# Kernel tuning notes

Hardware: AMD Instinct MI355X
Metric: run time of the kernel (lower is better)

Reference implementation:

```python
"""Hybrid decoder layer: macaron half-step SwiGLU -> parallel head-group token mixing
(differential attention with ALiBi | stick-breaking attention) -> macaron half-step SwiGLU.
Every sub-layer uses sandwich RMSNorm and adaLN shift/scale/gate from a per-sequence vector c.

Inputs:  x (BATCH, SEQ, D_MODEL) float32, c (BATCH, D_MODEL) float32, per-layer parameters
         stacked over a leading DEPTH axis.
Output:  (BATCH, SEQ, D_MODEL)
"""
import jax, jax.numpy as jnp
from jax import lax
import numpy as np

D_MODEL = 1024
BATCH = 4
SEQ = 8192
DEPTH = 1

HEAD_DIM = 64
DIFF_HEADS = 4
DIFF_V_DIM = 2 * HEAD_DIM
SB_HEADS = 8
D_DIFF = DIFF_HEADS * DIFF_V_DIM
D_SB = SB_HEADS * HEAD_DIM
D_MIX = D_DIFF + D_SB
D_FF = 2816
BLOCK_Q = 128
N_MOD = 9
RMS_EPS = 1e-6
FFN_RES_WEIGHT = 0.5
MIX_RES_WEIGHT = 1.0


def rms_norm(x, gain):
    xf = x.astype(jnp.float32)
    y = xf * lax.rsqrt(jnp.mean(xf * xf, axis=-1, keepdims=True) + RMS_EPS)
    return (y * gain.astype(jnp.float32)).astype(x.dtype)


def swiglu(h, w_gate, w_up, w_down):
    return (jax.nn.silu(h @ w_gate) * (h @ w_up)) @ w_down


def sandwich(x, f, g_pre, g_post, shift, scale, gate, res_w):
    h = rms_norm(x, g_pre) * (1.0 + scale[:, None, :]) + shift[:, None, :]
    y = rms_norm(f(h), g_post)
    return x + res_w * gate[:, None, :] * y


def alibi_slopes(n):
    return 2.0 ** (-8.0 * jnp.arange(1, n + 1, dtype=jnp.float32) / n)


def hybrid_mixer(h, w_in, w_out, lam_q1, lam_k1, lam_q2, lam_k2, diff_subln, sb_beta, lambda_init):
    B, S, _ = h.shape
    nb = S // BLOCK_Q
    scale = 1.0 / np.sqrt(HEAD_DIM).astype(np.float32)
    proj = h @ w_in
    dq, dk, dv, sq, sk, sv = jnp.split(proj, 6, axis=-1)
    dq = dq.reshape(B, S, DIFF_HEADS, 2, HEAD_DIM)
    dk = dk.reshape(B, S, DIFF_HEADS, 2, HEAD_DIM)
    dv = dv.reshape(B, S, DIFF_HEADS, DIFF_V_DIM)
    sq = sq.reshape(B, S, SB_HEADS, HEAD_DIM)
    sk = sk.reshape(B, S, SB_HEADS, HEAD_DIM)
    sv = sv.reshape(B, S, SB_HEADS, HEAD_DIM)

    f32 = jnp.float32
    lam = (jnp.exp(jnp.sum(lam_q1.astype(f32) * lam_k1.astype(f32)))
           - jnp.exp(jnp.sum(lam_q2.astype(f32) * lam_k2.astype(f32))) + lambda_init)
    slopes = alibi_slopes(DIFF_HEADS)
    key_pos = jnp.arange(S)

    dq_blk = dq.reshape(B, nb, BLOCK_Q, DIFF_HEADS, 2, HEAD_DIM).transpose(1, 0, 2, 3, 4, 5)
    sq_blk = sq.reshape(B, nb, BLOCK_Q, SB_HEADS, HEAD_DIM).transpose(1, 0, 2, 3, 4)

    def block(args):
        i, q_d, q_s = args
        q_pos = i * BLOCK_Q + jnp.arange(BLOCK_Q)
        dist = q_pos[:, None] - key_pos[None, :]
        s_d = jnp.einsum('bqhcd,bkhcd->bhcqk', q_d, dk).astype(f32) * scale
        s_d = s_d - slopes[None, :, None, None, None] * dist.astype(f32)
        s_d = jnp.where(dist >= 0, s_d, -jnp.inf)
        p = jax.nn.softmax(s_d, axis=-1)
        w_diff = p[:, :, 0] - lam * p[:, :, 1]
        o_d = jnp.einsum('bhqk,bkhe->bqhe', w_diff.astype(dv.dtype), dv)
        z = jnp.einsum('bqhd,bkhd->bhqk', q_s, sk).astype(f32) * scale
        strict = dist > 0
        log_beta = jax.nn.log_sigmoid(z)
        log_1m = jnp.where(strict, jax.nn.log_sigmoid(-z), 0.0)
        suffix = lax.cumsum(log_1m, axis=3, reverse=True) - log_1m
        att = jnp.where(strict, jnp.exp(log_beta + suffix), 0.0)
        o_s = jnp.einsum('bhqk,bkhd->bqhd', att.astype(sv.dtype), sv)
        return o_d, o_s

    o_d, o_s = lax.map(block, (jnp.arange(nb), dq_blk, sq_blk))
    o_d = o_d.transpose(1, 0, 2, 3, 4).reshape(B, S, DIFF_HEADS, DIFF_V_DIM)
    o_s = o_s.transpose(1, 0, 2, 3, 4).reshape(B, S, D_SB)
    o_d = (rms_norm(o_d, diff_subln) * (1.0 - lambda_init)).reshape(B, S, D_DIFF)
    o_s = rms_norm(o_s, sb_beta)
    return jnp.concatenate([o_d, o_s], axis=-1) @ w_out


def setup_inputs(seed: int = 0) -> dict:
    key = jax.random.key(seed)
    ks = jax.random.split(key, 24)
    f32 = jnp.float32
    nrm = lambda k, shape, s: jax.random.normal(k, shape, f32) * s
    gain = lambda k, n: 1.0 + nrm(k, (DEPTH, n), 0.02)
    D = D_MODEL
    return {
        "x": nrm(ks[0], (BATCH, SEQ, D), 1.0),
        "c": nrm(ks[1], (BATCH, D), 1.0),
        "w_ada": nrm(ks[2], (DEPTH, D, N_MOD * D), 0.5 * D ** -0.5),
        "b_ada": nrm(ks[3], (DEPTH, N_MOD * D), 0.01),
        "ffn1_g_pre": gain(ks[4], D),
        "ffn1_g_post": gain(ks[5], D),
        "ffn1_w_gate": nrm(ks[6], (DEPTH, D, D_FF), D ** -0.5),
        "ffn1_w_up": nrm(ks[7], (DEPTH, D, D_FF), D ** -0.5),
        "ffn1_w_down": nrm(ks[8], (DEPTH, D_FF, D), D_FF ** -0.5),
        "mix_g_pre": gain(ks[9], D),
        "mix_g_post": gain(ks[10], D),
        "w_in": nrm(ks[11], (DEPTH, D, 3 * D_MIX), D ** -0.5),
        "w_out": nrm(ks[12], (DEPTH, D_MIX, D), D_MIX ** -0.5),
        "lam_q1": nrm(ks[13], (DEPTH, HEAD_DIM), 0.1),
        "lam_k1": nrm(ks[14], (DEPTH, HEAD_DIM), 0.1),
        "lam_q2": nrm(ks[15], (DEPTH, HEAD_DIM), 0.1),
        "lam_k2": nrm(ks[16], (DEPTH, HEAD_DIM), 0.1),
        "diff_subln": gain(ks[17], DIFF_V_DIM),
        "sb_beta": gain(ks[18], D_SB),
        "ffn2_g_pre": gain(ks[19], D),
        "ffn2_g_post": gain(ks[20], D),
        "ffn2_w_gate": nrm(ks[21], (DEPTH, D, D_FF), D ** -0.5),
        "ffn2_w_up": nrm(ks[22], (DEPTH, D, D_FF), D ** -0.5),
        "ffn2_w_down": nrm(ks[23], (DEPTH, D_FF, D), D_FF ** -0.5),
    }


def reference(x, c, w_ada, b_ada, ffn1_g_pre, ffn1_g_post, ffn1_w_gate, ffn1_w_up, ffn1_w_down,
              mix_g_pre, mix_g_post, w_in, w_out, lam_q1, lam_k1, lam_q2, lam_k2, diff_subln, sb_beta,
              ffn2_g_pre, ffn2_g_post, ffn2_w_gate, ffn2_w_up, ffn2_w_down):
    for l in range(DEPTH):
        lambda_init = 0.8 - 0.6 * float(np.exp(-0.3 * l))
        mod = jax.nn.silu(c) @ w_ada[l] + b_ada[l]
        (sh1, sc1, g1, sh2, sc2, g2, sh3, sc3, g3) = jnp.split(mod, N_MOD, axis=-1)
        x = sandwich(x, lambda h: swiglu(h, ffn1_w_gate[l], ffn1_w_up[l], ffn1_w_down[l]),
                     ffn1_g_pre[l], ffn1_g_post[l], sh1, sc1, g1, FFN_RES_WEIGHT)
        x = sandwich(x, lambda h: hybrid_mixer(h, w_in[l], w_out[l], lam_q1[l], lam_k1[l], lam_q2[l],
                                               lam_k2[l], diff_subln[l], sb_beta[l], lambda_init),
                     mix_g_pre[l], mix_g_post[l], sh2, sc2, g2, MIX_RES_WEIGHT)
        x = sandwich(x, lambda h: swiglu(h, ffn2_w_gate[l], ffn2_w_up[l], ffn2_w_down[l]),
                     ffn2_g_pre[l], ffn2_g_post[l], sh3, sc3, g3, FFN_RES_WEIGHT)
    return x
```

## Files before the change

kernel.hip:

```cpp
#include <hip/hip_runtime.h>
#include <hip/hip_cooperative_groups.h>
#include <cstdio>
#include <cstdint>
#include <cmath>
namespace cg = cooperative_groups;
namespace pg8 {
#define PG8_LAS __attribute__((address_space(3)))
typedef unsigned short bf16_t;
typedef short bf16x8 __attribute__((ext_vector_type(8)));
typedef float f32x4 __attribute__((ext_vector_type(4)));
typedef unsigned u32x4 __attribute__((ext_vector_type(4)));
constexpr int BM = 256, BK = 64, HALF = 128, HTB = HALF * BK * 2  , STAGE_BYTES = 8 * HTB, NXCD = 8, WGM = 8;

__host__ __device__ __forceinline__ int lds_byte(int r, int c) { const int st = (r >> 4) * 2 + (c >> 5), rr = r & 15, cc = c & 31, ob = rr * 64 + cc * 2; return st * 1024 + (ob ^ (((ob >> 9) & 1) << 5)); }
__host__ __device__ __forceinline__ void stage_rc(int b, int& R, int& C) { const int st = b / 1024, sb = b % 1024, swz = sb ^ (((sb >> 9) & 1) << 5); R = (st >> 1) * 16 + swz / 64; C = (st & 1) * 32 + (swz % 64) / 2; }
__host__ __device__ __forceinline__ int perm32(int rho) { const int n = rho >> 4, i = rho & 15; return 8 * (i >> 2) + 4 * n + (i & 3); }

struct Unit { int pm, pn; };
struct Gemm { const bf16_t* A; const bf16_t* Bt; int M, N, K; };

struct StaticOrder {
    int nM, nN, nwg, G, c, wgm, rev;
    __host__ __device__ void init(int M, int N, int G_, int c_, int wgm_ = WGM, int rev_ = 0) { nM = M / BM; nN = N / BM; nwg = nM * nN; G = G_; c = c_; wgm = wgm_; rev = rev_; }
    __host__ __device__ bool next(int i, Unit& u) const {
// ... 408 lines not shown
                for (int r = 0; r < 16; ++r) {
                    float a0 = __builtin_amdgcn_exp2f(p0[r]), a1 = __builtin_amdgcn_exp2f(p1[r]);
                    if (diag) { if (!(k0 + crow(r, hi) < t)) a0 = 0.f; if (!(k0 + 32 + crow(r, hi) < t)) a1 = 0.f; }
                    p0[r] = a0; p1[r] = a1;
                }
                ts = xhalf_sum(ts);
                carry += ts;
                pf0 = pack8(p0, 0); pf1 = pack8(p0, 8); pf2 = pack8(p1, 0); pf3 = pack8(p1, 8);
                wdone = __all(carry < THR) != 0;
            }
#pragma unroll
            for (int d = 0; d < NDB; ++d) {
                const LAS unsigned char* vb = sb + KBUFB + d * 32 * KSTR + koff;
                const bf16x8 v0 = *(const LAS bf16x8*)(vb), v1 = *(const LAS bf16x8*)(vb + 32), v2 = *(const LAS bf16x8*)(vb + 64), v3 = *(const LAS bf16x8*)(vb + 96);
                o[d] = MFMA32(v0, pf0, o[d]); o[d] = MFMA32(v1, pf1, o[d]); o[d] = MFMA32(v2, pf2, o[d]); o[d] = MFMA32(v3, pf3, o[d]);
            }
        }
        if (hasn) ATT_STORE(hh ^ 1, hh ^ 1);
        if (lane == 0) flags[hh * 8 + wid] = wdone ? 1u : 0u;
        __syncthreads();
        if (!hasn) { fin = true; break; }
        { const unsigned f = flags[hh * 8 + (lane & 7)]; if (__all(f != 0u)) { fin = true; break; } }
        --kt;
      }
      if (fin) break;
    }
#undef ATT_LOAD
#undef ATT_STORE
    if (MODE == 0) {
        const float inv = 1.0f / xhalf_sum(lrun);
        bf16* op = (bf16*)Of + (rowbase + t) * 1024 + ocol + 4 * hi;
#pragma unroll
        for (int d = 0; d < NDB; ++d)
#pragma unroll
            for (int g = 0; g < 4; ++g) { u32x2 w; w.x = pk_bf16(o[d][4 * g] * inv, o[d][4 * g + 1] * inv); w.y = pk_bf16(o[d][4 * g + 2] * inv, o[d][4 * g + 3] * inv); *(GAS u32x2*)(op + 32 * d + 8 * g) = w; }
    } else {
        bf16* op = Ob + (rowbase + t) * 512 + ocol + 4 * hi;
#pragma unroll
        for (int d = 0; d < NDB; ++d)
#pragma unroll
            for (int g = 0; g < 4; ++g) { u32x2 w; w.x = pk_bf16(o[d][4 * g], o[d][4 * g + 1]); w.y = pk_bf16(o[d][4 * g + 2], o[d][4 * g + 3]); *(GAS u32x2*)(op + 32 * d + 8 * g) = w; }
    }
}
#undef MFMA32
}

#define XB_TMO      128
#define XB_XCNT(j)  (256  + 64 * (j))
#define XB_XSUB(j)  (1280 + 64 * (j))
#define XB_XGEN(j)  (2304 + 64 * (j))
#define XB_TOP      3328
#define XB_TOPGEN   3392
#define XCD_BAR_WORDS 3456
#define XB_SPIN_CAP (1u << 18)

__device__ __forceinline__ unsigned xb_ld(unsigned* p)              { return __hip_atomic_load(p, __ATOMIC_RELAXED, __HIP_MEMORY_SCOPE_AGENT); }
__device__ __forceinline__ unsigned xb_add(unsigned* p, unsigned v) { return __hip_atomic_fetch_add(p, v, __ATOMIC_RELAXED, __HIP_MEMORY_SCOPE_AGENT); }
__device__ __forceinline__ unsigned xb_xcc_id() { return (unsigned)__builtin_amdgcn_s_getreg((3 << 11) | 20) & 0xFu; }
#define XB_SPIN(cond, bar) do { unsigned _sp = 0; while (cond) { __builtin_amdgcn_s_sleep(1); \
    if ((++_sp & 255u) == 0u) { if (xb_ld(&(bar)[XB_TMO])) break; if (_sp > XB_SPIN_CAP) { atomicAdd(&(bar)[XB_TMO], 1u); break; } } } } while (0)

struct XcdBarrier {
    unsigned* bar; unsigned x;
    volatile LAS unsigned* st;
};

__device__ __forceinline__ XcdBarrier xcd_barrier_post(unsigned* bar, volatile LAS unsigned* st) {
    XcdBarrier b; b.bar = bar; b.x = xb_xcc_id(); b.st = st;
    if (threadIdx.x == 0) (void)xb_add(&bar[XB_XCNT(b.x)], 1u);
    return b;
}
__device__ __forceinline__ void xcd_barrier_complete(unsigned* bar, unsigned x, unsigned& nloc, unsigned& nx) {
    const unsigned G = gridDim.x * gridDim.y * gridDim.z;
    unsigned sum, cnt, mine, sp = 0u;
    for (;;) {
        sum = 0u; cnt = 0u; mine = 0u;
#pragma unroll
        for (unsigned j = 0; j < 16; ++j) { const unsigned c = xb_ld(&bar[XB_XCNT(j)]); sum += c; cnt += (c > 0u) ? 1u : 0u; mine = (j == x) ? c : mine; }
        if (sum == G) break;
        __builtin_amdgcn_s_sleep(1);
        if ((++sp & 255u) == 0u) { if (xb_ld(&bar[XB_TMO])) break; if (sp > XB_SPIN_CAP) { atomicAdd(&bar[XB_TMO], 1u); break; } }
    }
    nloc = mine > 0u ? mine : 1u; nx = cnt > 0u ? cnt : 1u;
}

__device__ __forceinline__ void xcd_barrier(const XcdBarrier& b) {
    asm volatile("s_waitcnt vmcnt(0)" ::: "memory");
    __syncthreads();
    if (threadIdx.x == 0) {
        unsigned* bar = b.bar;
        __builtin_amdgcn_s_waitcnt(0);
        unsigned nloc = b.st[0], nx = b.st[1];
        if (nloc == 0u) { xcd_barrier_complete(bar, b.x, nloc, nx); b.st[0] = nloc; b.st[1] = nx; }
        const unsigned old = xb_add(&bar[XB_XSUB(b.x)], 1u);
        const unsigned gen = old / nloc;
        if (old + 1u == (gen + 1u) * nloc) {
            __builtin_amdgcn_fence(__ATOMIC_RELEASE, "agent");
            asm volatile("s_waitcnt vmcnt(0)" ::: "memory");
            const unsigned og = xb_add(&bar[XB_TOP], 1u);
            const unsigned tg = og / nx;
            if (og + 1u == (tg + 1u) * nx) xb_add(&bar[XB_TOPGEN], 1u);
            else XB_SPIN(xb_ld(&bar[XB_TOPGEN]) == tg, bar);
            __builtin_amdgcn_fence(__ATOMIC_ACQUIRE, "agent");
            xb_add(&bar[XB_XGEN(b.x)], 1u);
            asm volatile("s_waitcnt vmcnt(0)" ::: "memory");
        } else {
            XB_SPIN(xb_ld(&bar[XB_XGEN(b.x)]) == gen, bar);
            __builtin_amdgcn_fence(__ATOMIC_ACQUIRE, "agent");
            asm volatile("s_waitcnt vmcnt(0)" ::: "memory");
        }
    }
    __syncthreads();
}

#ifndef WGM_GU
#define WGM_GU 4
#endif
#ifndef WGM_N1K
#define WGM_N1K 4
#endif
#ifndef WGM_IN
#define WGM_IN 4
#endif
#ifndef PHASE_MASK
#define PHASE_MASK 0xFFFF
#endif
#define PH(n) (((PHASE_MASK) >> (n)) & 1)
#ifndef DUP_MASK
#define DUP_MASK 0
#endif
#ifndef ATT_DUP
#define ATT_DUP 0
#endif
#define REP(n) for (int rep_ = 0; rep_ < 1 + (((DUP_MASK) >> (n)) & 1); ++rep_)
#ifndef ATT_PASS_MASK
#define ATT_PASS_MASK 3
#endif
struct Args { const float* in[24]; float* out; unsigned char* ws; };

__device__ __forceinline__ void transpose_item(const float* __restrict__ W, int K, int N, bf16* __restrict__ WT, int mode, LAS float* scr, int item, int lane) {
    const int nblk = N / 32, kb = item / nblk, nb = item % nblk, k0 = 64 * kb, n0 = 32 * nb;
#pragma unroll
    for (int i = 0; i < 8; ++i) { const int kk = 8 * i + (lane >> 3), nq = 4 * (lane & 7);
        const f32x4 v = __builtin_nontemporal_load((const GAS f32x4*)(W + (size_t)(k0 + kk) * N + n0 + nq)); LAS float* d = scr + kk * 33 + nq; d[0] = v.x; d[1] = v.y; d[2] = v.z; d[3] = v.w; }
    asm volatile("s_waitcnt lgkmcnt(0)" ::: "memory");
    const int c = lane & 7;
#pragma unroll
    for (int j = 0; j < 4; ++j) { const int n = (lane >> 3) + 8 * j; const LAS float* s = scr + (8 * c) * 33 + n;
        u32x4 o; o.x = pk_bf16(s[0 * 33], s[1 * 33]); o.y = pk_bf16(s[2 * 33], s[3 * 33]); o.z = pk_bf16(s[4 * 33], s[5 * 33]); o.w = pk_bf16(s[6 * 33], s[7 * 33]);
        const int ng = n0 + n; const int nr = (mode == 0) ? ng : (256 * (ng >> 7) + (ng & 127) + (mode == 2 ? 128 : 0));
        *(GAS u32x4*)(WT + (size_t)nr * K + k0 + 8 * c) = o; }
    asm volatile("s_waitcnt lgkmcnt(0)" ::: "memory");
}

template <bool HAS_F, bool HAS_H, bool XIN_B = false, bool XOUT_B = false>
__device__ __forceinline__ void rowpass(const void* xin_, const bf16* __restrict__ Fb, void* xout_, bf16* __restrict__ H,
                                        const float* __restrict__ gpost, const float* __restrict__ modp, int gi  , float resw,
                                        const float* __restrict__ gpre, int sci, int shi, int gw, int lane) {
    constexpr int RPW = M / 2048;
    const int row_lo = gw * RPW; const int b = row_lo / SEQ;
    const float* mb = modp + (size_t)b * (NMOD * DM);
    f32x4 Cg[4], A[4], Sh[4];
#pragma unroll
    for (int j = 0; j < 4; ++j) { const int col = 256 * j + 4 * lane;
        if (HAS_F) { const f32x4 g = *(const GAS f32x4*)(mb + gi * DM + col), gp = *(const GAS f32x4*)(gpost + col); Cg[j] = g * gp * resw; }
        if (HAS_H) { const f32x4 s = *(const GAS f32x4*)(mb + sci * DM + col), gp = *(const GAS f32x4*)(gpre + col); A[j] = gp * (s + 1.0f); Sh[j] = *(const GAS f32x4*)(mb + shi * DM + col); } }
    const float* xin = (const float*)xin_; const bf16* xinb = (const bf16*)xin_; float* xout = (float*)xout_; bf16* xoutb = (bf16*)xout_;
#define RP_LDX(dst, r, j) do { if (XIN_B) { const u32x2 w_ = __builtin_nontemporal_load((const GAS u32x2*)(xinb + (size_t)(r) * DM + 256 * (j) + 4 * lane)); \
        dst = (f32x4){__uint_as_float(w_.x << 16), __uint_as_float(w_.x & 0xffff0000u), __uint_as_float(w_.y << 16), __uint_as_float(w_.y & 0xffff0000u)}; } \
      else dst = __builtin_nontemporal_load((const GAS f32x4*)(xin + (size_t)(r) * DM + 256 * (j) + 4 * lane)); } while (0)
    f32x4 xn[4]; u32x2 fn[4];
#pragma unroll
    for (int j = 0; j < 4; ++j) { RP_LDX(xn[j], row_lo, j); if (HAS_F) fn[j] = __builtin_nontemporal_load((const GAS u32x2*)(Fb + (size_t)row_lo * DM + 256 * j + 4 * lane)); }
    for (int row = row_lo; row < row_lo + RPW; ++row) {
        f32x4 x[4]; u32x2 fwv[4];
#pragma unroll
        for (int j = 0; j < 4; ++j) { x[j] = xn[j]; if (HAS_F) fwv[j] = fn[j]; }
        { const int rn = (row + 1 < row_lo + RPW) ? row + 1 : row;
#pragma unroll
          for (int j = 0; j < 4; ++j) { RP_LDX(xn[j], rn, j); if (HAS_F) fn[j] = __builtin_nontemporal_load((const GAS u32x2*)(Fb + (size_t)rn * DM + 256 * j + 4 * lane)); } }
        if (HAS_F) {
            f32x4 f[4]; float ss = 0.f;
#pragma unroll
            for (int j = 0; j < 4; ++j) { const u32x2 fw = fwv[j];
                f[j] = (f32x4){__uint_as_float(fw.x << 16), __uint_as_float(fw.x & 0xffff0000u), __uint_as_float(fw.y << 16), __uint_as_float(fw.y & 0xffff0000u)}; ss += (f[j].x * f[j].x + f[j].y * f[j].y) + (f[j].z * f[j].z + f[j].w * f[j].w); }
            const float rstd = 1.0f / sqrtf(wave_sum(ss) * (1.0f / DM) + RMS_EPS);
#pragma unroll
            for (int j = 0; j < 4; ++j) { x[j] = x[j] + f[j] * rstd * Cg[j];
                if (XOUT_B) { u32x2 w; w.x = pk_bf16(x[j].x, x[j].y); w.y = pk_bf16(x[j].z, x[j].w); *(GAS u32x2*)(xoutb + (size_t)row * DM + 256 * j + 4 * lane) = w;
                    x[j] = (f32x4){__uint_as_float(w.x << 16), __uint_as_float(w.x & 0xffff0000u), __uint_as_float(w.y << 16), __uint_as_float(w.y & 0xffff0000u)}; }
                else __builtin_nontemporal_store(x[j], (GAS f32x4*)(xout + (size_t)row * DM + 256 * j + 4 * lane)); }
        }
        if (HAS_H) {
            float ss = 0.f;
#pragma unroll
            for (int j = 0; j < 4; ++j) ss += (x[j].x * x[j].x + x[j].y * x[j].y) + (x[j].z * x[j].z + x[j].w * x[j].w);
            const float rstd = 1.0f / sqrtf(wave_sum(ss) * (1.0f / DM) + RMS_EPS);
#pragma unroll
            for (int j = 0; j < 4; ++j) { const f32x4 h = x[j] * rstd * A[j] + Sh[j]; u32x2 w; w.x = pk_bf16(h.x, h.y); w.y = pk_bf16(h.z, h.w);
                *(GAS u32x2*)(H + (size_t)row * DM + 256 * j + 4 * lane) = w; }
        }
    }
}
#undef RP_LDX

__device__ __forceinline__ void rowpass_attn(const float* __restrict__ Od, const bf16* __restrict__ Os, bf16* __restrict__ H, const float* __restrict__ subln,
                                             const float* __restrict__ sbeta, float lam, int gw, int lane) {
    constexpr int RPW = M / 2048;
    const int hd = lane >> 4, e0 = 8 * (lane & 15);
    const f32x4 sl0 = *(const GAS f32x4*)(subln + e0), sl1 = *(const GAS f32x4*)(subln + e0 + 4);
    const f32x4 be0 = *(const GAS f32x4*)(sbeta + 8 * lane), be1 = *(const GAS f32x4*)(sbeta + 8 * lane + 4);
#define RA_UNPK(W_, V_) do { V_[0] = __uint_as_float(W_.x << 16); V_[1] = __uint_as_float(W_.x & 0xffff0000u); V_[2] = __uint_as_float(W_.y << 16); V_[3] = __uint_as_float(W_.y & 0xffff0000u); \
        V_[4] = __uint_as_float(W_.z << 16); V_[5] = __uint_as_float(W_.z & 0xffff0000u); V_[6] = __uint_as_float(W_.w << 16); V_[7] = __uint_as_float(W_.w & 0xffff0000u); } while (0)
    const int row_lo = gw * RPW;
    u32x4 n0 = __builtin_nontemporal_load((const GAS u32x4*)((const bf16*)Od + (size_t)row_lo * 1024 + hd * 256 + e0)), n1 = __builtin_nontemporal_load((const GAS u32x4*)((const bf16*)Od + (size_t)row_lo * 1024 + hd * 256 + 128 + e0));
    u32x4 ns = __builtin_nontemporal_load((const GAS u32x4*)(Os + (size_t)row_lo * 512 + 8 * lane));
    for (int row = row_lo; row < row_lo + RPW; ++row) {
        const u32x4 w0 = n0, w1 = n1, ws = ns;
        { const int rn = (row + 1 < row_lo + RPW) ? row + 1 : row;
          n0 = __builtin_nontemporal_load((const GAS u32x4*)((const bf16*)Od + (size_t)rn * 1024 + hd * 256 + e0)); n1 = __builtin_nontemporal_load((const GAS u32x4*)((const bf16*)Od + (size_t)rn * 1024 + hd * 256 + 128 + e0));
          ns = __builtin_nontemporal_load((const GAS u32x4*)(Os + (size_t)rn * 512 + 8 * lane)); }
        float a0[8], a1[8], v[8], sv[8];
        RA_UNPK(w0, a0); RA_UNPK(w1, a1); RA_UNPK(ws, sv);
        float ss = 0.f, s2 = 0.f;
#pragma unroll
        for (int i = 0; i < 8; ++i) { v[i] = a0[i] - a1[i] * lam; ss += v[i] * v[i]; s2 += sv[i] * sv[i]; }
        ss = row16_sum(ss);
        const float rstd = 0.8f / sqrtf(ss * (1.0f / 128.0f) + RMS_EPS);
        u32x4 od; od.x = pk_bf16(v[0] * rstd * sl0.x, v[1] * rstd * sl0.y); od.y = pk_bf16(v[2] * rstd * sl0.z, v[3] * rstd * sl0.w);
        od.z = pk_bf16(v[4] * rstd * sl1.x, v[5] * rstd * sl1.y); od.w = pk_bf16(v[6] * rstd * sl1.z, v[7] * rstd * sl1.w);
        *(GAS u32x4*)(H + (size_t)row * 1024 + hd * 128 + e0) = od;
        const float rstd2 = 1.0f / sqrtf(wave_sum(s2) * (1.0f / 512.0f) + RMS_EPS);
        u32x4 o; o.x = pk_bf16(sv[0] * rstd2 * be0.x, sv[1] * rstd2 * be0.y); o.y = pk_bf16(sv[2] * rstd2 * be0.z, sv[3] * rstd2 * be0.w);
        o.z = pk_bf16(sv[4] * rstd2 * be1.x, sv[5] * rstd2 * be1.y); o.w = pk_bf16(sv[6] * rstd2 * be1.z, sv[7] * rstd2 * be1.w);
        *(GAS u32x4*)(H + (size_t)row * 1024 + 512 + 8 * lane) = o;
    }
#undef RA_UNPK
}

#define KAS __attribute__((address_space(4)))
__device__ __forceinline__ const float* karg(int i) { const KAS char* ka = (const KAS char*)__builtin_amdgcn_kernarg_segment_ptr(); return (const float*)(*(const volatile KAS unsigned long long*)(ka + 8 * i)); }
#define AIN(i) karg(i)
__device__ __forceinline__ int fresh_tid() { int t = threadIdx.x; asm volatile("" : "+v"(t)); return t; }
__global__ void __launch_bounds__(512) fwd_megakernel(Args args) {
    extern __shared__ __attribute__((aligned(16))) unsigned char lds_raw[];
    cg::grid_group grid = cg::this_grid();
    LAS unsigned char* lds = (LAS unsigned char*)lds_raw;
    const int wave = __builtin_amdgcn_readfirstlane((int)threadIdx.x >> 6);
#define tid (fresh_tid())
#define lane (fresh_tid() & 63)
    const int G = gridDim.x, bx = blockIdx.x;
    const int vcu = (G % 8 == 0) ? (bx % 8) * (G / 8) + bx / 8 : bx;
    const int gw = vcu * 8 + wave, NGW = G * 8;
    unsigned* ctlw = (unsigned*)((unsigned char*)karg(25) + WS_CTLW);
    volatile LAS unsigned* MISC = (volatile LAS unsigned*)(lds + GEMM_LDS);
    if (tid < 64) MISC[tid] = 0u;
    __syncthreads();
    XcdBarrier bar = xcd_barrier_post(ctlw, MISC + 8);
#define WSP(off) ((unsigned char*)karg(25) + (off))
#define ctl ((float*)WSP(WS_CTL))
#define modp (((float*)WSP(WS_CTL)) + 1024)
#define out ((float*)karg(24))
#define Wgu1 ((bf16*)WSP(WS_WGU1))
#define Wd1 ((bf16*)WSP(WS_WD1))
#define Win ((bf16*)WSP(WS_WIN))
#define Wout ((bf16*)WSP(WS_WOUT))
#define Wgu2 ((bf16*)WSP(WS_WGU2))
#define Wd2 ((bf16*)WSP(WS_WD2))
#define H ((bf16*)WSP(WS_H))
#define F ((float*)WSP(WS_F))
#define ACT ((bf16*)WSP(WS_ACT))
#define QK ((bf16*)WSP(WS_ACT))
#define VtD ((bf16*)WSP(WS_VTD))
#define VtS ((bf16*)WSP(WS_VTS))
#define Osb ((bf16*)WSP(WS_OSB))
#define XB ((bf16*)WSP(WS_XB))
    if (PH(0)) REP(0) {
        if (bx < 144) {
            LAS float* sc = (LAS float*)lds;
            LAS float* red = sc + 4096;
            const float* c = AIN(1);
            for (int i = tid; i < 4096; i += 512) { const float v = c[i]; sc[i] = v / (1.0f + __expf(-v)); }
            __syncthreads();
            const int col = bx * 64 + (tid & 63), kg = tid >> 6;
            const float* wp = AIN(2) + (size_t)(kg * 128) * (NMOD * DM) + col;
            float a0 = 0.f, a1 = 0.f, a2 = 0.f, a3 = 0.f;
#pragma unroll 8
            for (int k = 0; k < 128; ++k) { const float w = __builtin_nontemporal_load((const GAS float*)wp + (size_t)k * (NMOD * DM)); const int kk = kg * 128 + k;
                a0 += sc[kk] * w; a1 += sc[1024 + kk] * w; a2 += sc[2048 + kk] * w; a3 += sc[3072 + kk] * w; }
            red[(kg * 4 + 0) * 64 + (tid & 63)] = a0; red[(kg * 4 + 1) * 64 + (tid & 63)] = a1; red[(kg * 4 + 2) * 64 + (tid & 63)] = a2; red[(kg * 4 + 3) * 64 + (tid & 63)] = a3;
            __syncthreads();
            if (tid < 256) { const int b = tid >> 6, cc = tid & 63; float s = 0.f;
#pragma unroll
                for (int g = 0; g < 8; ++g) s += red[(g * 4 + b) * 64 + cc];
                modp[(size_t)b * (NMOD * DM) + bx * 64 + cc] = s + AIN(3)[bx * 64 + cc]; }
            __syncthreads();
        }
        if (bx == G - 1 && wave == 0) {
            const float s1 = wave_sum(AIN(13)[lane] * AIN(14)[lane]), s2 = wave_sum(AIN(15)[lane] * AIN(16)[lane]);
            if (lane == 0) ctl[0] = __expf(s1) - __expf(s2) + 0.2f;
        }
        LAS float* scr = (LAS float*)(lds + wave * 16384);
        constexpr int I_G = (DM / 64) * (DFF / 32), I_D = (DFF / 64) * (DM / 32), I_IN = (DM / 64) * (3 * DM / 32), I_OUT = (DM / 64) * (DM / 32);
        constexpr int NITEMS = 6 * I_G + I_IN + I_OUT;
        static_assert(I_G == I_D, "item counts");
        for (int itx = gw; itx < NITEMS; itx += NGW) {
            int r = itx;
            if (r < I_G) { transpose_item(AIN(6), DM, DFF, Wgu1, 1, scr, r, lane); continue; } r -= I_G;
            if (r < I_G) { transpose_item(AIN(7), DM, DFF, Wgu1, 2, scr, r, lane); continue; } r -= I_G;
            if (r < I_D) { transpose_item(AIN(8), DFF, DM, Wd1, 0, scr, r, lane); continue; } r -= I_D;
            if (r < I_G) { transpose_item(AIN(21), DM, DFF, Wgu2, 1, scr, r, lane); continue; } r -= I_G;
            if (r < I_G) { transpose_item(AIN(22), DM, DFF, Wgu2, 2, scr, r, lane); continue; } r -= I_G;
            if (r < I_D) { transpose_item(AIN(23), DFF, DM, Wd2, 0, scr, r, lane); continue; } r -= I_D;
            if (r < I_IN) { transpose_item(AIN(11), DM, 3 * DM, Win, 0, scr, r, lane); continue; } r -= I_IN;
            transpose_item(AIN(12), DM, DM, Wout, 0, scr, r, lane);
        }
    }
    if (G == 0x7ffffff0) grid.sync();
    xcd_barrier(bar);
#ifdef EXTRA_SYNCS
    for (int es = 0; es < EXTRA_SYNCS; ++es) xcd_barrier(bar);
#endif
    if (PH(1)) REP(1) rowpass<false, true>(AIN(0), nullptr, nullptr, H, nullptr, modp, 0, 0.f, AIN(4), 1, 0, gw, lane);
    xcd_barrier(bar);
    if (PH(2)) REP(2) { pg8::Gemm g{H, Wgu1, M, 2 * DFF, DM}; pg8::StaticOrder S; S.init(M, 2 * DFF, G, bx, WGM_GU); pg8::EpiSwiglu E{ACT, DFF};
      pg8::gemm_phase<pg8::EpiSwiglu, pg8::StaticOrder, true, true>(lds, g, S, E); }
    xcd_barrier(bar);
    if (PH(3)) REP(3) { pg8::Gemm g{ACT, Wd1, M, DM, DFF}; pg8::StaticOrder S; S.init(M, DM, G, bx, WGM_N1K, 1); pg8::EpiBf16Out E{(bf16*)F, DM};
      pg8::gemm_phase<pg8::EpiBf16Out, pg8::StaticOrder, true, true>(lds, g, S, E); }
    xcd_barrier(bar);
    if (PH(4)) REP(4) rowpass<true, true, false, true>(AIN(0), (const bf16*)F, XB, H, AIN(5), modp, 2, 0.5f, AIN(9), 4, 3, gw, lane);
    xcd_barrier(bar);
    if (PH(5)) REP(5) { pg8::Gemm g{H, Win, M, 3 * DM, DM}; pg8::StaticOrder S; S.init(M, 3 * DM, G, bx, WGM_IN); pg8::EpiProj E{QK, VtD, VtS, C2, SEQ, ctlw + CW_KINF};
      pg8::gemm_phase<pg8::EpiProj, pg8::StaticOrder, true, true>(lds, g, S, E); }
    xcd_barrier(bar);
    if (PH(6)) {
        const unsigned* kinfw = ctlw + CW_KINF;
        LAS unsigned* uslot = (LAS unsigned*)(lds + att::FLAG_OFF + 128);
        const unsigned myx = xb_xcc_id() & 7u;
        for (int qi = 0; qi < 8; ++qi) {
            const unsigned xq = (myx + (unsigned)qi) & 7u;
            unsigned* qctr = ctlw + CW_QUEUE + 64 * xq;
            for (;;) {
                if (tid == 0) *uslot = atomicAdd(qctr, 1u);
                __syncthreads();
                const unsigned u = *uslot;
                __syncthreads();
                if (u >= 128u) break;
                const int h = 3 - (int)(u >> 5), qb = 31 - (int)(u & 31), b = (int)(xq >> 1), vh = 2 * h + (int)(xq & 1);
                const float slope2 = 1.4426950408889634f * exp2f(-2.0f * (float)(h + 1));
                const float kinfa = __uint_as_float(kinfw[(b * 8 + vh) * 2]), kinfb = __uint_as_float(kinfw[(b * 8 + vh) * 2 + 1]);
                att::attn_unit<0, 128>(lds, QK, vh * 64, 512 + vh * 64, VtD + ((size_t)(b * 512 + h * 128)) * SEQ, (size_t)b * SEQ, qb, slope2, kinfa, kinfb, F, nullptr, vh * 128);
            }
        }
        {
            unsigned* qctr = ctlw + CW_QUEUE + 64 * 8;
            for (;;) {
                if (tid == 0) *uslot = atomicAdd(qctr, 1u);
                __syncthreads();
                const unsigned u = *uslot;
                __syncthreads();
                if (u >= 1024u) break;
                const int v = (int)u, qb = 31 - (v >> 5), b = (v & 31) >> 3, h = v & 7;
                att::attn_unit<1, 64>(lds, QK, 1024 + h * 64, 1536 + h * 64, VtS + ((size_t)(b * 512 + h * 64)) * SEQ, (size_t)b * SEQ, qb, 0.f, 0.f, 0.f, nullptr, Osb, h * 64);
            }
        }
    }
    xcd_barrier(bar);
    if (PH(7)) REP(7) rowpass_attn(F, Osb, H, AIN(17), AIN(18), ctl[0], gw, lane);
    xcd_barrier(bar);
    if (PH(8)) REP(8) { pg8::Gemm g{H, Wout, M, DM, DM}; pg8::StaticOrder S; S.init(M, DM, G, bx, WGM_N1K); pg8::EpiBf16Out E{(bf16*)F, DM};
      pg8::gemm_phase<pg8::EpiBf16Out, pg8::StaticOrder, true, true>(lds, g, S, E); }
    xcd_barrier(bar);
    if (PH(9)) REP(9) rowpass<true, true, true, true>(XB, (const bf16*)F, XB, H, AIN(10), modp, 5, 1.0f, AIN(19), 7, 6, gw, lane);
    xcd_barrier(bar);
    if (PH(10)) REP(10) { pg8::Gemm g{H, Wgu2, M, 2 * DFF, DM}; pg8::StaticOrder S; S.init(M, 2 * DFF, G, bx, WGM_GU); pg8::EpiSwiglu E{ACT, DFF};
      pg8::gemm_phase<pg8::EpiSwiglu, pg8::StaticOrder, true, true>(lds, g, S, E); }
    xcd_barrier(bar);
    if (PH(11)) REP(11) { pg8::Gemm g{ACT, Wd2, M, DM, DFF}; pg8::StaticOrder S; S.init(M, DM, G, bx, WGM_N1K, 1); pg8::EpiBf16Out E{(bf16*)F, DM};
      pg8::gemm_phase<pg8::EpiBf16Out, pg8::StaticOrder, true, true>(lds, g, S, E); }
    xcd_barrier(bar);
    if (PH(12)) REP(12) rowpass<true, false, true, false>(XB, (const bf16*)F, out, nullptr, AIN(20), modp, 8, 0.5f, nullptr, 0, 0, gw, lane);
}
#undef ctl
#undef modp
#undef out
#undef Wgu1
#undef Wd1
#undef Win
#undef Wout
#undef Wgu2
#undef Wd2
#undef H
#undef F
#undef ACT
#undef QK
#undef VtD
#undef VtS
#undef Osb
#undef XB

#undef tid
#undef lane
extern "C" void kernel_launch(void* const* d_in, const int* in_sizes, int n_in, void* d_out, int out_size, void* d_ws, size_t ws_size, hipStream_t stream) {
    static int grid = 0;
    if (grid == 0) {
        if (n_in != 24 || out_size != M * DM || ws_size < WS_END) { fprintf(stderr, "kernel_launch: unexpected shapes (n_in %d out %d ws %zu)\n", n_in, out_size, ws_size); grid = -1; return; }
        int dev = 0, cus = 0, per_cu = 0;
        hipGetDevice(&dev); hipDeviceGetAttribute(&cus, hipDeviceAttributeMultiprocessorCount, dev);
        if (hipFuncSetAttribute((const void*)fwd_megakernel, hipFuncAttributeMaxDynamicSharedMemorySize, LDS_BYTES) != hipSuccess) { fprintf(stderr, "kernel_launch: hipFuncSetAttribute failed\n"); grid = -1; return; }
        if (hipOccupancyMaxActiveBlocksPerMultiprocessor(&per_cu, (const void*)fwd_megakernel, 512, LDS_BYTES) != hipSuccess || per_cu < 1) { fprintf(stderr, "kernel_launch: occupancy query says %d blocks per CU\n", per_cu); per_cu = 1; }
        (void)hipGetLastError();
        if (cus < 256) { fprintf(stderr, "kernel_launch: built for a 256-CU device (got %d CUs)\n", cus); grid = -1; return; }
        grid = 256;
    }
    if (grid < 0) return;
    if (hipMemsetAsync((char*)d_ws + WS_CTLW, 0, CTLW_BYTES, stream) != hipSuccess) { fprintf(stderr, "kernel_launch: memset of the control words failed\n"); return; }
    Args a{};
    for (int i = 0; i < 24; ++i) a.in[i] = (const float*)d_in[i];
    a.out = (float*)d_out; a.ws = (unsigned char*)d_ws;
    void* kargs[] = {&a};
    hipError_t e = hipLaunchCooperativeKernel((const void*)fwd_megakernel, dim3(grid), dim3(512), kargs, LDS_BYTES, stream);
    if (e != hipSuccess) fprintf(stderr, "cooperative launch failed: %s (grid %d)\n", hipGetErrorString(e), grid);
}
```

Measured before the change: 1.639 ms.

## Defer late-stage weight transposes into the attention phase work queue

Only the weights needed early (FFN1 and the input projection) are now transposed in the prologue. The Wout and FFN2 weight transposes move into a dynamic atomic-counter queue that runs after the attention units, inside the same phase. The aim is to shorten the serialized prologue by filling the load-imbalance tail of attention with work that is not needed until later. The new queue needs a fresh control counter slot and LDS slot, and must be zeroed correctly, or the work could be skipped or the slots could clash.

Result: no change. 1.631 ms (-0.5%).

```diff
diff --git a/kernel.hip b/kernel.hip
--- a/kernel.hip
+++ b/kernel.hip
@@ -734,18 +734,14 @@
         }
         LAS float* scr = (LAS float*)(lds + wave * 16384);
         constexpr int I_G = (DM / 64) * (DFF / 32), I_D = (DFF / 64) * (DM / 32), I_IN = (DM / 64) * (3 * DM / 32), I_OUT = (DM / 64) * (DM / 32);
-        constexpr int NITEMS = 6 * I_G + I_IN + I_OUT;
         static_assert(I_G == I_D, "item counts");
-        for (int itx = gw; itx < NITEMS; itx += NGW) {
+        constexpr int NEARLY = 3 * I_G + I_IN;
+        for (int itx = gw; itx < NEARLY; itx += NGW) {
             int r = itx;
             if (r < I_G) { transpose_item(AIN(6), DM, DFF, Wgu1, 1, scr, r, lane); continue; } r -= I_G;
             if (r < I_G) { transpose_item(AIN(7), DM, DFF, Wgu1, 2, scr, r, lane); continue; } r -= I_G;
             if (r < I_D) { transpose_item(AIN(8), DFF, DM, Wd1, 0, scr, r, lane); continue; } r -= I_D;
-            if (r < I_G) { transpose_item(AIN(21), DM, DFF, Wgu2, 1, scr, r, lane); continue; } r -= I_G;
-            if (r < I_G) { transpose_item(AIN(22), DM, DFF, Wgu2, 2, scr, r, lane); continue; } r -= I_G;
-            if (r < I_D) { transpose_item(AIN(23), DFF, DM, Wd2, 0, scr, r, lane); continue; } r -= I_D;
-            if (r < I_IN) { transpose_item(AIN(11), DM, 3 * DM, Win, 0, scr, r, lane); continue; } r -= I_IN;
-            transpose_item(AIN(12), DM, DM, Wout, 0, scr, r, lane);
+            transpose_item(AIN(11), DM, 3 * DM, Win, 0, scr, r, lane);
         }
     }
     if (G == 0x7ffffff0) grid.sync();
@@ -797,6 +793,27 @@
                 att::attn_unit<1, 64>(lds, QK, 1024 + h * 64, 1536 + h * 64, VtS + ((size_t)(b * 512 + h * 64)) * SEQ, (size_t)b * SEQ, qb, 0.f, 0.f, 0.f, nullptr, Osb, h * 64);
             }
         }
+        {
+            constexpr int I_G2 = (DM / 64) * (DFF / 32), I_OUT2 = (DM / 64) * (DM / 32), NLATE = 3 * I_G2 + I_OUT2;
+            unsigned* tq = ctlw + CW_QUEUE + 64 * 9;
+            volatile LAS unsigned* tslot = MISC + 32;
+            LAS float* scr = (LAS float*)(lds + wave * 16384);
+            for (;;) {
+                if (tid == 0) tslot[0] = atomicAdd(tq, 1u);
+                __syncthreads();
+                const unsigned ch = tslot[0];
+                __syncthreads();
+                if (ch * 8u >= (unsigned)NLATE) break;
+                int r = (int)ch * 8 + wave;
+                if (r < NLATE) {
+                    if (r < I_OUT2) transpose_item(AIN(12), DM, DM, Wout, 0, scr, r, lane);
+                    else { r -= I_OUT2;
+                        if (r < I_G2) transpose_item(AIN(21), DM, DFF, Wgu2, 1, scr, r, lane);
+                        else if (r < 2 * I_G2) transpose_item(AIN(22), DM, DFF, Wgu2, 2, scr, r - I_G2, lane);
+                        else transpose_item(AIN(23), DFF, DM, Wd2, 0, scr, r - 2 * I_G2, lane); }
+                }
+            }
+        }
     }
     xcd_barrier(bar);
     if (PH(7)) REP(7) rowpass_attn(F, Osb, H, AIN(17), AIN(18), ctl[0], gw, lane);
```
